# Performance work log

Hardware: AMD Instinct MI355X
Metric: run time of the kernel (lower is better)

The kernel has to match this reference:

```python
"""Two layers of a bidirectional hybrid encoder trunk with parallel gated token mixers.

Each layer:
  x <- x + RMSNorm_post( W_out( sum_i sigmoid(gate_i(h)) * P_i(branch_i) ) ),  h = RMSNorm_pre(x)
  x <- x + RMSNorm_post( ConvGatedMLP( RMSNorm_pre(x) ) )
Branches (all read h through ONE combined input projection):
  A: grouped-query attention, per-head RMS q/k norm, 2-D axial rotary over the token grid,
     bidirectional, swept in 128-query blocks.
  B: multi-scale centred average pooling (windows 2/4/8/16 per channel group) minus identity,
     per-group linear map, per-channel scale.
  C: 2-D neighbourhood attention over the grid (8 x 16 clamped window, gathered keys/values),
     learned per-head relative-offset bias.
Input  x: (BATCH, SEQ, D_MODEL) float32.  Output: (BATCH, SEQ, D_MODEL).
"""
import jax, jax.numpy as jnp
from jax import lax
import numpy as np

D_MODEL = 1024
BATCH = 16
SEQ = 2048
DEPTH = 2

GRID_W = 64
HEAD_DIM = 64
A_HEADS = 8
A_KV_HEADS = 2
A_GROUPS = A_HEADS // A_KV_HEADS
Q_BLOCK = 128
ROPE_THETA = 10000.0
POOL_WINDOWS = (2, 4, 8, 16)
POOL_GROUP = 128
POOL_WIDTH = POOL_GROUP * len(POOL_WINDOWS)
C_HEADS = 8
NA_ROWS = 8
NA_COLS = 16
A_Q = A_HEADS * HEAD_DIM
A_KV = A_KV_HEADS * HEAD_DIM
C_W = C_HEADS * HEAD_DIM
N_BRANCH = 3
BRANCH_WIDTH = 512
IN_WIDTHS = (A_Q, A_KV, A_KV, POOL_WIDTH, C_W, C_W, C_W, N_BRANCH * D_MODEL)
D_IN = sum(IN_WIDTHS)
D_FF = 2816
CONV_W = 3
EPS = 1e-6


def rmsnorm(x, g):
    xf = x.astype(jnp.float32)
    y = xf * lax.rsqrt(jnp.mean(xf * xf, axis=-1, keepdims=True) + EPS)
    return (y * g.astype(jnp.float32)).astype(x.dtype)


def rope_axis(x, pos):
    dim = x.shape[-1]
    half = dim // 2
    freqs = ROPE_THETA ** (-jnp.arange(0, dim, 2, dtype=jnp.float32) / dim)
    ang = pos.astype(jnp.float32)[:, None] * freqs[None, :]
    cos = jnp.cos(ang)[:, None, :]
    sin = jnp.sin(ang)[:, None, :]
    xf = x.astype(jnp.float32)
    x1, x2 = xf[..., :half], xf[..., half:]
    out = jnp.concatenate([x1 * cos - x2 * sin, x1 * sin + x2 * cos], axis=-1)
    return out.astype(x.dtype)


def rope_2d(x, row, col):
    half = x.shape[-1] // 2
    return jnp.concatenate([rope_axis(x[..., :half], row), rope_axis(x[..., half:], col)], axis=-1)


def global_axial_attention(q, k, v, gq, gk):
    B, S = q.shape[0], q.shape[1]
    t = jnp.arange(S)
    row, col = t // GRID_W, t % GRID_W
    q = rmsnorm(q.reshape(B, S, A_HEADS, HEAD_DIM), gq)
    k = rmsnorm(k.reshape(B, S, A_KV_HEADS, HEAD_DIM), gk)
    v = v.reshape(B, S, A_KV_HEADS, HEAD_DIM)
    q = rope_2d(q, row, col) * (HEAD_DIM ** -0.5)
    k = rope_2d(k, row, col)
    nb = S // Q_BLOCK
    qb = q.reshape(B, nb, Q_BLOCK, A_KV_HEADS, A_GROUPS, HEAD_DIM).transpose(1, 0, 2, 3, 4, 5)

    def block(qi):
        s = jnp.einsum('bqkgd,bskd->bkgqs', qi, k).astype(jnp.float32)
        p = jax.nn.softmax(s, axis=-1)
        return jnp.einsum('bkgqs,bskd->bqkgd', p.astype(v.dtype), v)

    o = lax.map(block, qb)
    return o.transpose(1, 0, 2, 3, 4, 5).reshape(B, S, A_Q)


def pool_mixer(u, w_pool, pool_scale):
    B, S = u.shape[0], u.shape[1]
    uf = u.astype(jnp.float32)
    cs = jnp.concatenate([jnp.zeros((B, 1, POOL_WIDTH), jnp.float32), jnp.cumsum(uf, axis=1)], axis=1)
    t = jnp.arange(S)
    outs = []
    for g, w in enumerate(POOL_WINDOWS):
        sl = slice(g * POOL_GROUP, (g + 1) * POOL_GROUP)
        lo = jnp.clip(t - w // 2, 0, S)
        hi = jnp.clip(t + w - w // 2, 0, S)
        csg = cs[..., sl]
        mean = (csg[:, hi] - csg[:, lo]) / (hi - lo).astype(jnp.float32)[None, :, None]
        diff = (mean - uf[..., sl]).astype(u.dtype)
        outs.append(jnp.einsum('bsc,cd->bsd', diff, w_pool[g]))
    return jnp.concatenate(outs, axis=-1) * pool_scale


def neighbourhood_attention(q, k, v, rpb):
    B, S = q.shape[0], q.shape[1]
    rows = S // GRID_W
    win_r = min(NA_ROWS, rows)
    qg = q.reshape(B, rows, GRID_W, C_HEADS, HEAD_DIM) * (HEAD_DIM ** -0.5)
    kg = k.reshape(B, rows, GRID_W, C_HEADS, HEAD_DIM)
    vg = v.reshape(B, rows, GRID_W, C_HEADS, HEAD_DIM)
    col = jnp.arange(GRID_W)
    col_start = jnp.clip(col - NA_COLS // 2, 0, GRID_W - NA_COLS)
    col_idx = col_start[:, None] + jnp.arange(NA_COLS)[None, :]
    dc = col_idx - col[:, None] + (NA_COLS - 1)

    def row_block(args):
        r, q_row = args
        rs = jnp.clip(r - win_r // 2, 0, rows - win_r)
        k_rows = lax.dynamic_slice_in_dim(kg, rs, win_r, axis=1)
        v_rows = lax.dynamic_slice_in_dim(vg, rs, win_r, axis=1)
        k_nb = k_rows[:, :, col_idx]
        v_nb = v_rows[:, :, col_idx]
        dr = rs + jnp.arange(win_r) - r + (NA_ROWS - 1)
        bias = rpb[:, dr[None, :, None], dc[:, None, :]]
        s = jnp.einsum('bqhd,brqjhd->bhqrj', q_row, k_nb).astype(jnp.float32)
        s = s + bias.astype(jnp.float32)[None]
        p = jax.nn.softmax(s.reshape(B, C_HEADS, GRID_W, win_r * NA_COLS), axis=-1)
        p = p.reshape(B, C_HEADS, GRID_W, win_r, NA_COLS).astype(v.dtype)
        return jnp.einsum('bhqrj,brqjhd->bqhd', p, v_nb)

    o = lax.map(row_block, (jnp.arange(rows), qg.transpose(1, 0, 2, 3, 4)))
    return o.transpose(1, 0, 2, 3, 4).reshape(B, S, C_W)


def conv_gated_mlp(h, w_up, conv_w, conv_b, w_down):
    up = jnp.einsum('bsd,df->bsf', h, w_up)
    pad = jnp.pad(up, ((0, 0), (1, 1), (0, 0)))
    up = pad[:, :-2] * conv_w[0] + pad[:, 1:-1] * conv_w[1] + pad[:, 2:] * conv_w[2] + conv_b
    val, gate = up[..., :D_FF], up[..., D_FF:]
    return jnp.einsum('bsf,fd->bsd', jax.nn.gelu(gate, approximate=True) * val, w_down)


def setup_inputs(seed: int = 0) -> dict:
    key = jax.random.key(seed)
    ks = jax.random.split(key, 20)
    n = lambda k, shape, s: jax.random.normal(k, shape, jnp.float32) * s
    L, D = DEPTH, D_MODEL
    return {
        "x": n(ks[0], (BATCH, SEQ, D), 1.0),
        "norm_mix_pre": 1.0 + n(ks[1], (L, D), 0.1),
        "norm_mix_post": 1.0 + n(ks[2], (L, D), 0.1),
        "norm_ffn_pre": 1.0 + n(ks[3], (L, D), 0.1),
        "norm_ffn_post": 1.0 + n(ks[4], (L, D), 0.1),
        "w_in": n(ks[5], (L, D, D_IN), D ** -0.5),
        "b_gate": n(ks[6], (L, N_BRANCH * D), 0.1),
        "qk_norm_q": 1.0 + n(ks[7], (L, HEAD_DIM), 0.1),
        "qk_norm_k": 1.0 + n(ks[8], (L, HEAD_DIM), 0.1),
        "w_pool": n(ks[9], (L, len(POOL_WINDOWS), POOL_GROUP, POOL_GROUP), POOL_GROUP ** -0.5),
        "pool_scale": 1.0 + n(ks[10], (L, POOL_WIDTH), 0.1),
        "rpb": n(ks[11], (L, C_HEADS, 2 * NA_ROWS - 1, 2 * NA_COLS - 1), 0.5),
        "w_branch": n(ks[12], (L, N_BRANCH, BRANCH_WIDTH, D), BRANCH_WIDTH ** -0.5),
        "w_out": n(ks[13], (L, D, D), D ** -0.5),
        "w_up": n(ks[14], (L, D, 2 * D_FF), D ** -0.5),
        "conv_w": n(ks[15], (L, CONV_W, 2 * D_FF), CONV_W ** -0.5),
        "conv_b": n(ks[16], (L, 2 * D_FF), 0.01),
        "w_down": n(ks[17], (L, D_FF, D), D_FF ** -0.5),
    }


def reference(x, norm_mix_pre, norm_mix_post, norm_ffn_pre, norm_ffn_post, w_in, b_gate,
              qk_norm_q, qk_norm_k, w_pool, pool_scale, rpb, w_branch, w_out,
              w_up, conv_w, conv_b, w_down):
    B, S = x.shape[0], x.shape[1]
    splits = [int(s) for s in np.cumsum(IN_WIDTHS)[:-1]]
    for l in range(DEPTH):
        h = rmsnorm(x, norm_mix_pre[l])
        proj = jnp.einsum('bsd,de->bse', h, w_in[l])
        qa, ka, va, pu, qc, kc, vc, gl = jnp.split(proj, splits, axis=-1)
        ya = global_axial_attention(qa, ka, va, qk_norm_q[l], qk_norm_k[l])
        yb = pool_mixer(pu, w_pool[l], pool_scale[l])
        yc = neighbourhood_attention(qc, kc, vc, rpb[l])
        ys = jnp.stack([ya, yb, yc], axis=2)
        z = jnp.einsum('bsnc,ncd->bsnd', ys, w_branch[l])
        gates = jax.nn.sigmoid(gl + b_gate[l]).reshape(B, S, N_BRANCH, D_MODEL)
        merged = jnp.sum(gates * z, axis=2)
        mix = jnp.einsum('bsd,de->bse', merged, w_out[l])
        x = x + rmsnorm(mix, norm_mix_post[l])
        h = rmsnorm(x, norm_ffn_pre[l])
        f = conv_gated_mlp(h, w_up[l], conv_w[l], conv_b[l], w_down[l])
        x = x + rmsnorm(f, norm_ffn_post[l])
    return x
```

## Files before the change

kernel.hip:

```cpp
#include <hip/hip_runtime.h>
#include <hip/hip_cooperative_groups.h>
#include <cstdio>
#include <cstdint>
namespace cg = cooperative_groups;

namespace pg8 {
#define PG8_LAS __attribute__((address_space(3)))
typedef unsigned short bf16_t;
typedef short bf16x8 __attribute__((ext_vector_type(8)));
typedef float f32x4 __attribute__((ext_vector_type(4)));
typedef unsigned u32x4 __attribute__((ext_vector_type(4)));
constexpr int BM = 256, BK = 64, HALF = 128, HTB = HALF * BK * 2, STAGE_BYTES = 8 * HTB, NXCD = 8, WGM = 8;

__host__ __device__ __forceinline__ int lds_byte(int r, int c) { const int st = (r >> 4) * 2 + (c >> 5), rr = r & 15, cc = c & 31, ob = rr * 64 + cc * 2; return st * 1024 + (ob ^ (((ob >> 9) & 1) << 5)); }
__host__ __device__ __forceinline__ void stage_rc(int b, int& R, int& C) { const int st = b / 1024, sb = b % 1024, swz = sb ^ (((sb >> 9) & 1) << 5); R = (st >> 1) * 16 + swz / 64; C = (st & 1) * 32 + (swz % 64) / 2; }
__host__ __device__ __forceinline__ int perm32(int rho) { const int n = rho >> 4, i = rho & 15; return 8 * (i >> 2) + 4 * n + (i & 3); }

struct Unit { int pm, pn, n; size_t aoff, boff; };
struct Gemm { const bf16_t* A; const bf16_t* Bt; int lda, ldb, K; };

__device__ __forceinline__ void tile_of(int L, int nM, int nN, int& pm, int& pn) {
    const int nwg = nM * nN; int wgid = L; { const int q = nwg / NXCD, r = nwg % NXCD, xcd = wgid % NXCD, off = wgid / NXCD; wgid = (xcd < r ? xcd * (q + 1) : r * (q + 1) + (xcd - r) * q) + off; }
    const int nig = WGM * nN, gid = wgid / nig, fm = gid * WGM, gsz = (nM - fm) < WGM ? (nM - fm) : WGM;
    pm = fm + ((wgid % nig) % gsz); pn = (wgid % nig) / gsz;
// ... 86 lines not shown
            PG8_LDA(At, 0, 1); PG8_STAGE(PG8_SA(0, 0), a2, voffA);
            PG8_BAR; PG8_WAIT_L(0); PG8_MMA(1, 0, At, B0); PG8_BAR; PG8_SCHED;
            PG8_STAGE(PG8_SB(0, 1), b2 + hstepB, voffB);
            PG8_WAIT_V(6); PG8_BAR; PG8_MMA(1, 1, At, B1); PG8_BAR;
            PG8_LDB(B0, 1, 0); PG8_SCHED; PG8_LDA(At, 1, 0); PG8_STAGE(PG8_SA(0, 1), a2 + hstepA, voffA);
            PG8_WAIT_L(8); PG8_BAR; PG8_WAIT_L(0); PG8_MMA(0, 0, At, B0); PG8_BAR; PG8_SCHED;
            PG8_LDB(B1, 1, 1); PG8_STAGE(PG8_SB(1, 0), b3, voffB);
            PG8_BAR; PG8_WAIT_L(0); PG8_MMA(0, 1, At, B1); PG8_BAR;
            PG8_LDA(At, 1, 1); PG8_STAGE(PG8_SA(1, 0), a3, voffA);
            PG8_BAR; PG8_WAIT_L(0); PG8_MMA(1, 0, At, B0); PG8_BAR; PG8_SCHED;
            PG8_STAGE(PG8_SB(1, 1), b3 + hstepB, voffB);
            PG8_WAIT_V(6); PG8_BAR; PG8_MMA(1, 1, At, B1); PG8_BAR;
            }
        }
        if constexpr (ALIGN_EPI) { if (wr == 0) PG8_BAR; }
        if constexpr (!Epi::AFTER_DRAIN) { E(acc, cur, wr, wc, fr, fq); S.done(cur); }
        if (!has_next) break;
#pragma unroll
        for (int a = 0; a < 2; ++a)
#pragma unroll
            for (int b = 0; b < 2; ++b)
#pragma unroll
                for (int m = 0; m < 4; ++m)
#pragma unroll
                    for (int n = 0; n < 2; ++n) acc[a][b][m][n] = (f32x4){0.f, 0.f, 0.f, 0.f};
        cur = nxt; cA = nA; cB = nB; ++ui;
        if constexpr (ALIGN_EPI) { if (wr == 1) PG8_BAR; }
    }
    PG8_WAIT_V(0);
    if constexpr (!ALIGN_EPI) { if (wr == 0) PG8_BAR; }
    PG8_BAR;
    if constexpr (Epi::AFTER_DRAIN) { E.fused(acc, cur, wr, wc, fr, fq, lds, wid, lane); S.done(cur); }
#undef PG8_SA
#undef PG8_SB
#undef PG8_STAGE
#undef PG8_LDA
#undef PG8_LDB
#undef PG8_MMA
#undef PG8_WAIT_V
#undef PG8_WAIT_L
// ... 6 lines not shown
typedef short bf16x8 __attribute__((ext_vector_type(8)));
typedef float f32x4 __attribute__((ext_vector_type(4)));
typedef float f32x16 __attribute__((ext_vector_type(16)));
typedef unsigned u32x4 __attribute__((ext_vector_type(4)));
typedef unsigned u32x2 __attribute__((ext_vector_type(2)));
#define LAS __attribute__((address_space(3)))

constexpr int NTOK = 32768, DM = 1024, SEQ = 2048, DIN = 5888, DFF = 2816, DUP = 5632;
constexpr int C_KA = 512, C_VA = 640, C_POOL = 768, C_QC = 1280, C_KC = 1792, C_VC = 2304, C_GATE = 2816;
constexpr float EPS = 1e-6f, LOG2E = 1.4426950408889634f;
constexpr size_t MiB = (size_t)1 << 20;
constexpr size_t WS_W = 1 * MiB;
constexpr size_t WS_XN = 68 * MiB;
constexpr size_t WS_BIG = 132 * MiB;
constexpr size_t WS_VAT = 500 * MiB;
constexpr size_t WS_END = 508 * MiB;
constexpr size_t OW_IN = 0, OW_BR = 12058624, OW_OUT = 15204352, OW_UP = 17301504, OW_DN = 28835840, OW_POOL = 34603008;
constexpr int LDS_BYTES = 131072 + 1024;

__device__ __forceinline__ float bf2f(unsigned v) { return __uint_as_float(v << 16); }
__device__ __forceinline__ float bflo(unsigned u) { return __uint_as_float(u << 16); }
__device__ __forceinline__ float bfhi(unsigned u) { return __uint_as_float(u & 0xffff0000u); }
__device__ __forceinline__ unsigned pk2(float lo, float hi) { return pg8::cvt_pk_bf16(lo, hi); }
__device__ __forceinline__ float wave_sum(float v) {
#pragma unroll
    for (int o = 1; o < 64; o <<= 1) v += __shfl_xor(v, o);
    return v;
}
__device__ __forceinline__ float wave_max(float v) {
#pragma unroll
    for (int o = 1; o < 64; o <<= 1) v = fmaxf(v, __shfl_xor(v, o));
    return v;
}

struct EpiPlain {
    static constexpr bool PERM = true, AFTER_DRAIN = false;
    bf16_t* O; int ldc;
    __device__ __forceinline__ void operator()(const f32x4 (&acc)[2][2][4][2], const pg8::Unit& u, int wr, int wc, int fr, int fq) const {
        const int row0 = u.pm * 256 + wr * 64 + fr, col0 = u.pn * 256 + wc * 32 + 8 * fq;
#pragma unroll
        for (int ai = 0; ai < 2; ++ai)
#pragma unroll
            for (int m = 0; m < 4; ++m) { bf16_t* rowp = O + (size_t)(row0 + ai * 128 + m * 16) * ldc + col0;
#pragma unroll
                for (int bj = 0; bj < 2; ++bj) { const f32x4 v0 = acc[ai][bj][m][0], v1 = acc[ai][bj][m][1];
                    u32x4 w; w.x = pk2(v0[0], v0[1]); w.y = pk2(v0[2], v0[3]); w.z = pk2(v1[0], v1[1]); w.w = pk2(v1[2], v1[3]);
                    *(u32x4*)(rowp + bj * 128) = w; } }
    }
};
struct EpiProj {
    static constexpr bool PERM = true, AFTER_DRAIN = false;
    bf16_t* O; const float* bgate;
    __device__ __forceinline__ void operator()(const f32x4 (&acc)[2][2][4][2], const pg8::Unit& u, int wr, int wc, int fr, int fq) const {
        const int row0 = u.pm * 256 + wr * 64 + fr, col0 = u.pn * 256 + wc * 32 + 8 * fq;
        const bool gate = (u.pn >= 11);
        f32x4 bv[2][2];
#pragma unroll
        for (int bj = 0; bj < 2; ++bj)
#pragma unroll
            for (int n = 0; n < 2; ++n) bv[bj][n] = gate ? *(const f32x4*)(bgate + (col0 - C_GATE) + bj * 128 + 4 * n) : (f32x4){0.f, 0.f, 0.f, 0.f};
#pragma unroll
        for (int ai = 0; ai < 2; ++ai)
#pragma unroll
            for (int m = 0; m < 4; ++m) { bf16_t* rowp = O + (size_t)(row0 + ai * 128 + m * 16) * DIN + col0;
#pragma unroll
                for (int bj = 0; bj < 2; ++bj) { f32x4 v0 = acc[ai][bj][m][0], v1 = acc[ai][bj][m][1];
                    if (gate) {
#pragma unroll
                        for (int j = 0; j < 4; ++j) { v0[j] = __builtin_amdgcn_rcpf(1.f + __expf(-(v0[j] + bv[bj][0][j]))); v1[j] = __builtin_amdgcn_rcpf(1.f + __expf(-(v1[j] + bv[bj][1][j]))); }
                    }
                    u32x4 w; w.x = pk2(v0[0], v0[1]); w.y = pk2(v0[2], v0[3]); w.z = pk2(v1[0], v1[1]); w.w = pk2(v1[2], v1[3]);
                    *(u32x4*)(rowp + bj * 128) = w; } }
    }
};
struct EpiBranch {
    static constexpr bool PERM = true, AFTER_DRAIN = false;
    const bf16_t* P; bf16_t* MG;
    __device__ __forceinline__ void operator()(const f32x4 (&acc)[2][2][4][2], const pg8::Unit& u, int wr, int wc, int fr, int fq) const {
        const int row0 = u.pm * 256 + wr * 64 + fr, col0 = u.pn * 256 + wc * 32 + 8 * fq;
#pragma unroll
        for (int ai = 0; ai < 2; ++ai)
#pragma unroll
            for (int m = 0; m < 4; ++m) { const size_t r = (size_t)(row0 + ai * 128 + m * 16);
#pragma unroll
                for (int bj = 0; bj < 2; ++bj) { const int c = col0 + bj * 128;
                    const u32x4 gt = *(const u32x4*)(P + r * DIN + C_GATE + u.n * 1024 + c);
                    const f32x4 a0 = acc[ai][bj][m][0], a1 = acc[ai][bj][m][1];
                    float v[8];
                    v[0] = a0[0] * bflo(gt.x); v[1] = a0[1] * bfhi(gt.x); v[2] = a0[2] * bflo(gt.y); v[3] = a0[3] * bfhi(gt.y);
                    v[4] = a1[0] * bflo(gt.z); v[5] = a1[1] * bfhi(gt.z); v[6] = a1[2] * bflo(gt.w); v[7] = a1[3] * bfhi(gt.w);
                    bf16_t* mp = MG + r * DM + c;
                    if (u.n > 0) { const u32x4 od = *(const u32x4*)mp;
                        v[0] += bflo(od.x); v[1] += bfhi(od.x); v[2] += bflo(od.y); v[3] += bfhi(od.y); v[4] += bflo(od.z); v[5] += bfhi(od.z); v[6] += bflo(od.w); v[7] += bfhi(od.w); }
                    u32x4 w; w.x = pk2(v[0], v[1]); w.y = pk2(v[2], v[3]); w.z = pk2(v[4], v[5]); w.w = pk2(v[6], v[7]);
                    *(u32x4*)mp = w; } }
    }
};
struct BranchSched {
    int G, c;
    __device__ __forceinline__ bool next(int i, pg8::Unit& u) const {
        const int t = i / 3, n = i - 3 * t; const long L = (long)t * G + c; if (L >= 512) return false;
        pg8::tile_of((int)L, 128, 4, u.pm, u.pn); u.n = n;
        const int colA = (n == 0) ? 0 : (n == 1 ? C_POOL : C_QC);
        u.aoff = ((size_t)u.pm * 256 * DIN + colA) * 2; u.boff = ((size_t)(n * 1024 + u.pn * 256) * 512) * 2; return true;
    }
    __device__ __forceinline__ void a_ready(const pg8::Unit&) const {}
    __device__ __forceinline__ void done(const pg8::Unit&) const {}
};
struct EpiUp {
    static constexpr bool PERM = true, AFTER_DRAIN = false;
    bf16_t* O; bf16_t* HALO;
    __device__ __forceinline__ void operator()(const f32x4 (&acc)[2][2][4][2], const pg8::Unit& u, int wr, int wc, int fr, int fq) const {
        const int row0 = u.pm * 256 + wr * 64 + fr, col0 = u.pn * 256 + wc * 32 + 8 * fq;
        const bool val = (u.pn < 11);
#pragma unroll
        for (int ai = 0; ai < 2; ++ai)
#pragma unroll
            for (int m = 0; m < 4; ++m) { bf16_t* rowp = O + (size_t)(row0 + ai * 128 + m * 16) * DUP + col0;
#pragma unroll
                for (int bj = 0; bj < 2; ++bj) { const f32x4 v0 = acc[ai][bj][m][0], v1 = acc[ai][bj][m][1];
                    u32x4 w; w.x = pk2(v0[0], v0[1]); w.y = pk2(v0[2], v0[3]); w.z = pk2(v1[0], v1[1]); w.w = pk2(v1[2], v1[3]);
                    *(u32x4*)(rowp + bj * 128) = w;
                    if (val && m == 0 && fr == 0)  *(u32x4*)(HALO + ((size_t)((u.pm * 4 + ai * 2 + wr) * 2 + 0)) * DFF + col0 + bj * 128) = w;
                    if (val && m == 3 && fr == 15) *(u32x4*)(HALO + ((size_t)((u.pm * 4 + ai * 2 + wr) * 2 + 1)) * DFF + col0 + bj * 128) = w; } }
    }
};

struct Ctx {
    const float* in[18]; float* out; unsigned char* ws; unsigned char* lds; int G;
};

__device__ __forceinline__ void transpose_item(const float* W, int K, int N, bf16_t* WT, float* scr, int item, int lane) {
    const int nblk = N / 32, kb = item / nblk, nb = item % nblk, k0 = 64 * kb, n0 = 32 * nb;
#pragma unroll 8
    for (int i = 0; i < 32; ++i) { const int kk = 2 * i + (lane >> 5); scr[kk * 33 + (lane & 31)] = W[(size_t)(k0 + kk) * N + n0 + (lane & 31)]; }
    asm volatile("s_waitcnt lgkmcnt(0)" ::: "memory");
    const int c = lane & 7;
#pragma unroll
    for (int j = 0; j < 4; ++j) { const int n = (lane >> 3) + 8 * j; const float* s = scr + (8 * c) * 33 + n;
// ... 49 lines not shown
        float v = 0.f;
        if ((k >> 7) == g) v = C.in[9][((size_t)(l * 4 + g) * 128 + (k & 127)) * 128 + (n & 127)] * C.in[10][l * 512 + n];
        Wb[OW_POOL + idx] = (bf16_t)(pk2(v, 0.f) & 0xffffu);
    }
    bf16_t* XN = (bf16_t*)(C.ws + WS_XN);
    for (int m = gw; m < NTOK; m += NGW) norm_row(C.in[0] + (size_t)m * DM, C.in[1], XN + (size_t)m * DM, lane);
}

__device__ __forceinline__ void p2_prep(const Ctx& C, int l) {
    bf16_t* P = (bf16_t*)(C.ws + WS_BIG);
    bf16_t* DIFF = (bf16_t*)(C.ws + WS_XN);
    bf16_t* VCT = (bf16_t*)(C.ws + WS_XN + 32 * MiB);
    bf16_t* VAT = (bf16_t*)(C.ws + WS_VAT);
    bf16_t* T1 = (bf16_t*)C.lds;
    bf16_t* T2 = (bf16_t*)(C.lds + 17408);
    const float* gq = C.in[7] + l * 64; const float* gk = C.in[8] + l * 64;
    int tid_ = threadIdx.x; asm volatile("" : "+v"(tid_)); const int tid = tid_, lane = tid & 63, wave = __builtin_amdgcn_readfirstlane(tid >> 6); (void)tid; (void)lane; (void)wave;
    const int w = wave;
    const float gql = gq[lane], gkl = gk[lane];
    const float freq = __builtin_amdgcn_exp2f(-13.287712379549449f * (float)(lane & 15) * (1.f / 16.f));
    for (int u = blockIdx.x; u < NTOK / 64; u += C.G) {
        const int tok0 = u * 64, b = tok0 >> 11, s0 = tok0 & 2047;
        for (int i = tid; i < 64 * 16; i += 512) { const int r = i >> 4, c = i & 15; *(u32x4*)(T1 + r * 136 + 8 * c) = *(const u32x4*)(P + (size_t)(tok0 + r) * DIN + C_VA + 8 * c); }
        for (int i = tid; i < 64 * 64; i += 512) { const int r = i >> 6, c = i & 63; *(u32x4*)(T2 + r * 520 + 8 * c) = *(const u32x4*)(P + (size_t)(tok0 + r) * DIN + C_VC + 8 * c); }
        for (int tt = 0; tt < 8; ++tt) {
            const int tok = tok0 + w * 8 + tt, t = tok & 2047;
            const float pos = (float)((lane < 32) ? (t >> 6) : (t & 63));
            const float ang = pos * freq; const float cs = __cosf(ang), sn = __sinf(ang);
            bf16_t* row = P + (size_t)tok * DIN;
            float xv[10];
#pragma unroll
            for (int hh = 0; hh < 10; ++hh) xv[hh] = bf2f(row[hh * 64 + lane]);
#pragma unroll
            for (int hh = 0; hh < 10; ++hh) {
                const float x = xv[hh];
                const float rs = rsqrtf(wave_sum(x * x) * (1.f / 64.f) + EPS);
                const float y = x * rs * (hh < 8 ? gql : gkl);
                const float pr = __shfl_xor(y, 16);
                float o = y * cs + ((lane & 16) ? pr : -pr) * sn;
                if (hh < 8) o *= 0.125f * LOG2E;
                row[hh * 64 + lane] = (bf16_t)(pk2(o, 0.f) & 0xffffu);
            }
        }
        for (int j = 0; j < 8; ++j) {
            const int item = tid + 512 * j, tk = item >> 6, ch8 = item & 63, g = ch8 >> 4, hw = 1 << g;
            const int t = s0 + tk; int lo = t - hw; if (lo < 0) lo = 0; int hi = t + hw; if (hi > SEQ) hi = SEQ;
            const bf16_t* base = P + (size_t)(b * SEQ) * DIN + C_POOL + 8 * ch8;
            float sum[8];
#pragma unroll
            for (int e = 0; e < 8; ++e) sum[e] = 0.f;
            for (int r = lo; r < hi; ++r) { const u32x4 v = *(const u32x4*)(base + (size_t)r * DIN);
                sum[0] += bflo(v.x); sum[1] += bfhi(v.x); sum[2] += bflo(v.y); sum[3] += bfhi(v.y); sum[4] += bflo(v.z); sum[5] += bfhi(v.z); sum[6] += bflo(v.w); sum[7] += bfhi(v.w); }
            const float inv = 1.f / (float)(hi - lo);
            const u32x4 sv = *(const u32x4*)(base + (size_t)t * DIN);
            u32x4 o; o.x = pk2(sum[0] * inv - bflo(sv.x), sum[1] * inv - bfhi(sv.x)); o.y = pk2(sum[2] * inv - bflo(sv.y), sum[3] * inv - bfhi(sv.y));
            o.z = pk2(sum[4] * inv - bflo(sv.z), sum[5] * inv - bfhi(sv.z)); o.w = pk2(sum[6] * inv - bflo(sv.w), sum[7] * inv - bfhi(sv.w));
            *(u32x4*)(DIFF + (size_t)(tok0 + tk) * 512 + 8 * ch8) = o;
        }
        __syncthreads();
        { const int rw = tid >> 2, seg = tid & 3; unsigned pkd[8];
#pragma unroll
          for (int k = 0; k < 8; ++k) pkd[k] = (unsigned)T1[(seg * 16 + 2 * k) * 136 + rw] | ((unsigned)T1[(seg * 16 + 2 * k + 1) * 136 + rw] << 16);
          bf16_t* dst = VAT + ((size_t)(b * 128 + rw)) * SEQ + s0 + seg * 16;
          *(u32x4*)dst = (u32x4){pkd[0], pkd[1], pkd[2], pkd[3]}; *(u32x4*)(dst + 8) = (u32x4){pkd[4], pkd[5], pkd[6], pkd[7]}; }
        { bf16_t* dst = VCT + ((size_t)(b * 512 + tid)) * SEQ + s0;
#pragma unroll
          for (int q4 = 0; q4 < 8; ++q4) { unsigned pkd[4];
#pragma unroll
// ... 2 lines not shown
        __syncthreads();
    }
}

__device__ __forceinline__ void p3_attn(const Ctx& C, int l, int dummy) {
    bf16_t* P = (bf16_t*)(C.ws + WS_BIG);
    const bf16_t* VAT = (const bf16_t*)(C.ws + WS_VAT);
    int tid_ = threadIdx.x; asm volatile("" : "+v"(tid_)); const int tid = tid_, lane = tid & 63, wave = __builtin_amdgcn_readfirstlane(tid >> 6); (void)tid; (void)lane; (void)wave;
    const int w = wave, hi = lane >> 5, l32 = lane & 31;
    const float Mb = 8.f * LOG2E * wave_max(fabsf(C.in[7][l * 64 + lane])) * wave_max(fabsf(C.in[8][l * 64 + lane]));
    const int pm = (l32 & ~12) | ((l32 & 4) << 1) | ((l32 & 8) >> 1);
    bf16_t* Ks = (bf16_t*)C.lds;
    bf16_t* Vs = Ks + 2 * 64 * 72;
    const int sr = tid >> 3, sc = tid & 7;
    for (int u = blockIdx.x; u < 1024; u += C.G) {
        const int b = u >> 6, h = (u >> 3) & 7, qb = u & 7, kvh = h >> 2;
        bf16_t* Qrow = P + (size_t)(b * SEQ + qb * 256 + w * 32 + l32) * DIN + h * 64;
        bf16x8 qf[4];
#pragma unroll
        for (int ks = 0; ks < 4; ++ks) qf[ks] = *(const bf16x8*)(Qrow + 16 * ks + 8 * hi);
        const bf16_t* Kg = P + (size_t)(b * SEQ + sr) * DIN + C_KA + kvh * 64 + 8 * sc;
        const bf16_t* Vg = VAT + (size_t)((b * 2 + kvh) * 64 + sr) * SEQ + 8 * sc;
        f32x16 O0, O1;
#pragma unroll
        for (int i = 0; i < 16; ++i) { O0[i] = 0.f; O1[i] = 0.f; }
        float lsum = 0.f;
        u32x4 kreg = *(const u32x4*)Kg, vreg = *(const u32x4*)Vg;
        __syncthreads();
        *(u32x4*)(Ks + sr * 72 + 8 * sc) = kreg; *(u32x4*)(Vs + sr * 72 + 8 * sc) = vreg;
        __syncthreads();
        for (int t = 0; t < 32; ++t) {
            const int buf = t & 1;
            if (t + 1 < 32) { kreg = *(const u32x4*)(Kg + (size_t)(t + 1) * 64 * DIN); vreg = *(const u32x4*)(Vg + (t + 1) * 64); }
            const bf16_t* Kb = Ks + buf * 64 * 72; const bf16_t* Vb = Vs + buf * 64 * 72;
            f32x16 S0, S1;
#pragma unroll
            for (int i = 0; i < 16; ++i) { S0[i] = 0.f; S1[i] = 0.f; }
#pragma unroll
            for (int ks = 0; ks < 4; ++ks) {
                const bf16x8 k0 = *(const bf16x8*)(Kb + pm * 72 + 16 * ks + 8 * hi);
                const bf16x8 k1 = *(const bf16x8*)(Kb + (32 + pm) * 72 + 16 * ks + 8 * hi);
                S0 = __builtin_amdgcn_mfma_f32_32x32x16_bf16(k0, qf[ks], S0, 0, 0, 0);
                S1 = __builtin_amdgcn_mfma_f32_32x32x16_bf16(k1, qf[ks], S1, 0, 0, 0);
            }
            float ls = 0.f;
#pragma unroll
            for (int i = 0; i < 16; ++i) { S0[i] = __builtin_amdgcn_exp2f(S0[i] - Mb); S1[i] = __builtin_amdgcn_exp2f(S1[i] - Mb); ls += S0[i] + S1[i]; }
            lsum += ls;
            bf16x8 p[4];
            { u32x4 a; a.x = pk2(S0[0], S0[1]); a.y = pk2(S0[2], S0[3]); a.z = pk2(S0[4], S0[5]); a.w = pk2(S0[6], S0[7]); p[0] = __builtin_bit_cast(bf16x8, a); }
            { u32x4 a; a.x = pk2(S0[8], S0[9]); a.y = pk2(S0[10], S0[11]); a.z = pk2(S0[12], S0[13]); a.w = pk2(S0[14], S0[15]); p[1] = __builtin_bit_cast(bf16x8, a); }
            { u32x4 a; a.x = pk2(S1[0], S1[1]); a.y = pk2(S1[2], S1[3]); a.z = pk2(S1[4], S1[5]); a.w = pk2(S1[6], S1[7]); p[2] = __builtin_bit_cast(bf16x8, a); }
            { u32x4 a; a.x = pk2(S1[8], S1[9]); a.y = pk2(S1[10], S1[11]); a.z = pk2(S1[12], S1[13]); a.w = pk2(S1[14], S1[15]); p[3] = __builtin_bit_cast(bf16x8, a); }
#pragma unroll
            for (int jj = 0; jj < 4; ++jj) {
                const bf16x8 v0 = *(const bf16x8*)(Vb + l32 * 72 + 16 * jj + 8 * hi);
                const bf16x8 v1 = *(const bf16x8*)(Vb + (32 + l32) * 72 + 16 * jj + 8 * hi);
                O0 = __builtin_amdgcn_mfma_f32_32x32x16_bf16(v0, p[jj], O0, 0, 0, 0);
                O1 = __builtin_amdgcn_mfma_f32_32x32x16_bf16(v1, p[jj], O1, 0, 0, 0);
            }
            if (t + 1 < 32) { *(u32x4*)(Ks + (buf ^ 1) * 64 * 72 + sr * 72 + 8 * sc) = kreg; *(u32x4*)(Vs + (buf ^ 1) * 64 * 72 + sr * 72 + 8 * sc) = vreg; }
            __syncthreads();
        }
        const float inv = 1.f / (lsum + __shfl_xor(lsum, 32));
        bf16_t* Orow = dummy ? ((bf16_t*)C.out + ((size_t)(Qrow - P) & (size_t)0x3ffffc0)) : Qrow;
#pragma unroll
        for (int i4 = 0; i4 < 4; ++i4) {
            u32x2 a; a.x = pk2(O0[4 * i4] * inv, O0[4 * i4 + 1] * inv); a.y = pk2(O0[4 * i4 + 2] * inv, O0[4 * i4 + 3] * inv);
            *(u32x2*)(Orow + 8 * i4 + 4 * hi) = a;
            u32x2 c; c.x = pk2(O1[4 * i4] * inv, O1[4 * i4 + 1] * inv); c.y = pk2(O1[4 * i4 + 2] * inv, O1[4 * i4 + 3] * inv);
            *(u32x2*)(Orow + 32 + 8 * i4 + 4 * hi) = c;
        }
    }
}

__device__ __forceinline__ void p3_natten(const Ctx& C, int l, int dummy) {
    bf16_t* P = (bf16_t*)(C.ws + WS_BIG);
    const bf16_t* VCT = (const bf16_t*)(C.ws + WS_XN + 32 * MiB);
    int tid_ = threadIdx.x; asm volatile("" : "+v"(tid_)); const int tid = tid_, lane = tid & 63, wave = __builtin_amdgcn_readfirstlane(tid >> 6); (void)tid; (void)lane; (void)wave;
    const int h = wave, q = lane & 15, Qr = lane >> 4;
    const float* rpb = C.in[11] + (size_t)(l * 8 + h) * 15 * 31;
    for (int u = blockIdx.x; u < 2048; u += C.G) {
        const int b = u >> 7, r = (u >> 2) & 31, cgp = u & 3, c0 = cgp * 16;
        int kc0 = c0 - 8; kc0 = kc0 < 0 ? 0 : (kc0 > 32 ? 32 : kc0);
        int rs = r - 4; rs = rs < 0 ? 0 : (rs > 24 ? 24 : rs);
        const int c = c0 + q; int cs = c - 8; cs = cs < 0 ? 0 : (cs > 48 ? 48 : cs);
        bf16_t* qrow = P + (size_t)(b * SEQ + r * 64 + c) * DIN + C_QC + h * 64;
        const bf16x8 q0 = *(const bf16x8*)(qrow + 8 * Qr), q1 = *(const bf16x8*)(qrow + 32 + 8 * Qr);
        const int kcolA = 8 * (q >> 2) + (q & 3);
        f32x4 S[8][2];
#pragma unroll
        for (int rr = 0; rr < 8; ++rr) {
#pragma unroll
            for (int a = 0; a < 2; ++a) {
                const bf16_t* kp = P + (size_t)(b * SEQ + (rs + rr) * 64 + kc0 + kcolA + 4 * a) * DIN + C_KC + h * 64 + 8 * Qr;
                const bf16x8 k0 = *(const bf16x8*)kp, k1 = *(const bf16x8*)(kp + 32);
                f32x4 s = {0.f, 0.f, 0.f, 0.f};
                s = __builtin_amdgcn_mfma_f32_16x16x32_bf16(k0, q0, s, 0, 0, 0);
// ... 40 lines not shown
            }
        }
        bf16_t* orow = dummy ? ((bf16_t*)C.out + ((size_t)(qrow - P) & (size_t)0x3ffffc0)) : qrow;
#pragma unroll
        for (int d = 0; d < 4; ++d) { u32x2 o; o.x = pk2(O[d][0] * inv, O[d][1] * inv); o.y = pk2(O[d][2] * inv, O[d][3] * inv); *(u32x2*)(orow + 16 * d + 4 * Qr) = o; }
    }
}

__device__ __forceinline__ void unpack8(const u32x4 v, float* f) { f[0] = bflo(v.x); f[1] = bfhi(v.x); f[2] = bflo(v.y); f[3] = bfhi(v.y); f[4] = bflo(v.z); f[5] = bfhi(v.z); f[6] = bflo(v.w); f[7] = bfhi(v.w); }
__device__ __forceinline__ void p8_convact(const Ctx& C, int l) {
    bf16_t* UP = (bf16_t*)(C.ws + WS_BIG);
    const bf16_t* HALO = (const bf16_t*)(C.ws + WS_VAT);
    const float* cw = C.in[15] + (size_t)l * 3 * DUP; const float* cb = C.in[16] + (size_t)l * DUP;
    int tid_ = threadIdx.x; asm volatile("" : "+v"(tid_)); const int tid = tid_, lane = tid & 63, wave = __builtin_amdgcn_readfirstlane(tid >> 6); (void)tid; (void)lane; (void)wave;
    const u32x4 zero = {0u, 0u, 0u, 0u};
    for (int it = blockIdx.x * 512 + tid; it < 512 * 352; it += C.G * 512) {
        const int ch = it / 352, ct = it - ch * 352, f = 8 * ct, row0 = ch * 64;
        float w0v[8], w1v[8], w2v[8], bvv[8], w0g[8], w1g[8], w2g[8], bgg[8];
#pragma unroll
        for (int e = 0; e < 8; ++e) { w0v[e] = cw[f + e]; w1v[e] = cw[DUP + f + e]; w2v[e] = cw[2 * DUP + f + e]; bvv[e] = cb[f + e];
            w0g[e] = cw[DFF + f + e]; w1g[e] = cw[DUP + DFF + f + e]; w2g[e] = cw[2 * DUP + DFF + f + e]; bgg[e] = cb[DFF + f + e]; }
        bf16_t* vp = UP + (size_t)row0 * DUP + f; const bf16_t* gp = vp + DFF;
        const bool first = (row0 & 2047) == 0, last = ((row0 + 64) & 2047) == 0;
        u32x4 pv = first ? zero : *(const u32x4*)(HALO + (size_t)((ch - 1) * 2 + 1) * DFF + f);
        u32x4 pg = first ? zero : *(const u32x4*)(gp - DUP);
        u32x4 cv = *(const u32x4*)vp, cgt = *(const u32x4*)gp;
        for (int r4 = 0; r4 < 64; r4 += 4) {
            u32x4 nv[4], ng[4];
#pragma unroll
            for (int k = 0; k < 4; ++k) {
                const int r = r4 + k + 1;
                if (r < 64) { nv[k] = *(const u32x4*)(vp + (size_t)r * DUP); ng[k] = *(const u32x4*)(gp + (size_t)r * DUP); }
                else { nv[k] = last ? zero : *(const u32x4*)(HALO + (size_t)((ch + 1) * 2) * DFF + f); ng[k] = last ? zero : *(const u32x4*)(gp + (size_t)64 * DUP); }
            }
#pragma unroll
            for (int k = 0; k < 4; ++k) {
                float a[8], bq[8], c[8], ga[8], gb[8], gc[8];
                unpack8(pv, a); unpack8(cv, bq); unpack8(nv[k], c); unpack8(pg, ga); unpack8(cgt, gb); unpack8(ng[k], gc);
                float o[8];
#pragma unroll
                for (int e = 0; e < 8; ++e) {
                    const float val = a[e] * w0v[e] + bq[e] * w1v[e] + c[e] * w2v[e] + bvv[e];
                    const float x = ga[e] * w0g[e] + gb[e] * w1g[e] + gc[e] * w2g[e] + bgg[e];
                    const float t2 = 1.5957691216057308f * (x + 0.044715f * x * x * x);
                    const float ge = x * __builtin_amdgcn_rcpf(1.f + __expf(-t2));
                    o[e] = ge * val;
                }
                u32x4 ov; ov.x = pk2(o[0], o[1]); ov.y = pk2(o[2], o[3]); ov.z = pk2(o[4], o[5]); ov.w = pk2(o[6], o[7]);
// ... 216 lines not shown
```

Before: 4.260 ms.

## Accumulate gated branch GEMMs in registers, fuse q-norm/rope into attention, rework stage mappings

The branch-projection epilogue keeps the accumulator across the three branch units and rescales it by gate ratios (g_n/g_{n+1}), so the merged tensor is written once instead of read-modify-written per branch. Query RMS norm and 2-D rotary move into the attention kernel's Q load, and the prep stage handles only keys with a reshaped lane layout. The attention K/V prefetch deepens to two tiles ahead. Pooling uses a fixed unrolled 16-tap loop with a per-group item order. Conv-activation chunks shrink from 64 to 32 rows with finer halo records, and attention and neighbourhood work are remapped per XCD when the grid is 256. The gate-ratio trick divides by clamped gates, which risks precision loss when a gate is near zero.

```diff
diff --git a/kernel.hip b/kernel.hip
--- a/kernel.hip
+++ b/kernel.hip
@@ -124,8 +124,10 @@
             }
         }
         if constexpr (ALIGN_EPI) { if (wr == 0) PG8_BAR; }
-        if constexpr (!Epi::AFTER_DRAIN) { E(acc, cur, wr, wc, fr, fq); S.done(cur); }
+        bool fin_ = true;
+        if constexpr (Epi::KEEP) { fin_ = E.run(acc, cur, wr, wc, fr, fq); } else if constexpr (!Epi::AFTER_DRAIN) { E(acc, cur, wr, wc, fr, fq); S.done(cur); }
         if (!has_next) break;
+        if (fin_) {
 #pragma unroll
         for (int a = 0; a < 2; ++a)
 #pragma unroll
@@ -134,6 +136,7 @@
                 for (int m = 0; m < 4; ++m)
 #pragma unroll
                     for (int n = 0; n < 2; ++n) acc[a][b][m][n] = (f32x4){0.f, 0.f, 0.f, 0.f};
+        }
         cur = nxt; cA = nA; cB = nB; ++ui;
         if constexpr (ALIGN_EPI) { if (wr == 1) PG8_BAR; }
     }
@@ -170,7 +173,7 @@
 constexpr size_t WS_XN = 68 * MiB;
 constexpr size_t WS_BIG = 132 * MiB;
 constexpr size_t WS_VAT = 500 * MiB;
-constexpr size_t WS_END = 508 * MiB;
+constexpr size_t WS_END = 511 * MiB;
 constexpr size_t OW_IN = 0, OW_BR = 12058624, OW_OUT = 15204352, OW_UP = 17301504, OW_DN = 28835840, OW_POOL = 34603008;
 constexpr int LDS_BYTES = 131072 + 1024;
 
@@ -190,7 +193,7 @@
 }
 
 struct EpiPlain {
-    static constexpr bool PERM = true, AFTER_DRAIN = false;
+    static constexpr bool PERM = true, AFTER_DRAIN = false, KEEP = false;
     bf16_t* O; int ldc;
     __device__ __forceinline__ void operator()(const f32x4 (&acc)[2][2][4][2], const pg8::Unit& u, int wr, int wc, int fr, int fq) const {
         const int row0 = u.pm * 256 + wr * 64 + fr, col0 = u.pn * 256 + wc * 32 + 8 * fq;
@@ -205,7 +208,7 @@
     }
 };
 struct EpiProj {
-    static constexpr bool PERM = true, AFTER_DRAIN = false;
+    static constexpr bool PERM = true, AFTER_DRAIN = false, KEEP = false;
     bf16_t* O; const float* bgate;
     __device__ __forceinline__ void operator()(const f32x4 (&acc)[2][2][4][2], const pg8::Unit& u, int wr, int wc, int fr, int fq) const {
         const int row0 = u.pm * 256 + wr * 64 + fr, col0 = u.pn * 256 + wc * 32 + 8 * fq;
@@ -230,9 +233,9 @@
     }
 };
 struct EpiBranch {
-    static constexpr bool PERM = true, AFTER_DRAIN = false;
+    static constexpr bool PERM = true, AFTER_DRAIN = false, KEEP = true;
     const bf16_t* P; bf16_t* MG;
-    __device__ __forceinline__ void operator()(const f32x4 (&acc)[2][2][4][2], const pg8::Unit& u, int wr, int wc, int fr, int fq) const {
+    __device__ __forceinline__ bool run(f32x4 (&acc)[2][2][4][2], const pg8::Unit& u, int wr, int wc, int fr, int fq) const {
         const int row0 = u.pm * 256 + wr * 64 + fr, col0 = u.pn * 256 + wc * 32 + 8 * fq;
 #pragma unroll
         for (int ai = 0; ai < 2; ++ai)
@@ -240,16 +243,24 @@
             for (int m = 0; m < 4; ++m) { const size_t r = (size_t)(row0 + ai * 128 + m * 16);
 #pragma unroll
                 for (int bj = 0; bj < 2; ++bj) { const int c = col0 + bj * 128;
-                    const u32x4 gt = *(const u32x4*)(P + r * DIN + C_GATE + u.n * 1024 + c);
-                    const f32x4 a0 = acc[ai][bj][m][0], a1 = acc[ai][bj][m][1];
-                    float v[8];
-                    v[0] = a0[0] * bflo(gt.x); v[1] = a0[1] * bfhi(gt.x); v[2] = a0[2] * bflo(gt.y); v[3] = a0[3] * bfhi(gt.y);
-                    v[4] = a1[0] * bflo(gt.z); v[5] = a1[1] * bfhi(gt.z); v[6] = a1[2] * bflo(gt.w); v[7] = a1[3] * bfhi(gt.w);
-                    bf16_t* mp = MG + r * DM + c;
-                    if (u.n > 0) { const u32x4 od = *(const u32x4*)mp;
-                        v[0] += bflo(od.x); v[1] += bfhi(od.x); v[2] += bflo(od.y); v[3] += bfhi(od.y); v[4] += bflo(od.z); v[5] += bfhi(od.z); v[6] += bflo(od.w); v[7] += bfhi(od.w); }
-                    u32x4 w; w.x = pk2(v[0], v[1]); w.y = pk2(v[2], v[3]); w.z = pk2(v[4], v[5]); w.w = pk2(v[6], v[7]);
-                    *(u32x4*)mp = w; } }
+                    const bf16_t* gp = P + r * DIN + C_GATE + u.n * 1024 + c;
+                    const u32x4 gt = *(const u32x4*)gp;
+                    float g[8]; g[0] = bflo(gt.x); g[1] = bfhi(gt.x); g[2] = bflo(gt.y); g[3] = bfhi(gt.y); g[4] = bflo(gt.z); g[5] = bfhi(gt.z); g[6] = bflo(gt.w); g[7] = bfhi(gt.w);
+                    if (u.n > 0) {
+#pragma unroll
+                        for (int e = 0; e < 8; ++e) g[e] = fmaxf(g[e], 1e-6f);
+                    }
+                    if (u.n < 2) { const u32x4 gn = *(const u32x4*)(gp + 1024);
+                        float h[8]; h[0] = bflo(gn.x); h[1] = bfhi(gn.x); h[2] = bflo(gn.y); h[3] = bfhi(gn.y); h[4] = bflo(gn.z); h[5] = bfhi(gn.z); h[6] = bflo(gn.w); h[7] = bfhi(gn.w);
+#pragma unroll
+                        for (int e = 0; e < 8; ++e) g[e] = g[e] * __builtin_amdgcn_rcpf(fmaxf(h[e], 1e-6f));
+                    }
+                    f32x4 a0 = acc[ai][bj][m][0], a1 = acc[ai][bj][m][1];
+                    a0[0] *= g[0]; a0[1] *= g[1]; a0[2] *= g[2]; a0[3] *= g[3]; a1[0] *= g[4]; a1[1] *= g[5]; a1[2] *= g[6]; a1[3] *= g[7];
+                    if (u.n < 2) { acc[ai][bj][m][0] = a0; acc[ai][bj][m][1] = a1; }
+                    else { u32x4 w; w.x = pk2(a0[0], a0[1]); w.y = pk2(a0[2], a0[3]); w.z = pk2(a1[0], a1[1]); w.w = pk2(a1[2], a1[3]);
+                        *(u32x4*)(MG + r * DM + c) = w; } } }
+        return u.n == 2;
     }
 };
 struct BranchSched {
@@ -264,7 +275,7 @@
     __device__ __forceinline__ void done(const pg8::Unit&) const {}
 };
 struct EpiUp {
-    static constexpr bool PERM = true, AFTER_DRAIN = false;
+    static constexpr bool PERM = true, AFTER_DRAIN = false, KEEP = false;
     bf16_t* O; bf16_t* HALO;
     __device__ __forceinline__ void operator()(const f32x4 (&acc)[2][2][4][2], const pg8::Unit& u, int wr, int wc, int fr, int fq) const {
         const int row0 = u.pm * 256 + wr * 64 + fr, col0 = u.pn * 256 + wc * 32 + 8 * fq;
@@ -277,8 +288,8 @@
                 for (int bj = 0; bj < 2; ++bj) { const f32x4 v0 = acc[ai][bj][m][0], v1 = acc[ai][bj][m][1];
                     u32x4 w; w.x = pk2(v0[0], v0[1]); w.y = pk2(v0[2], v0[3]); w.z = pk2(v1[0], v1[1]); w.w = pk2(v1[2], v1[3]);
                     *(u32x4*)(rowp + bj * 128) = w;
-                    if (val && m == 0 && fr == 0)  *(u32x4*)(HALO + ((size_t)((u.pm * 4 + ai * 2 + wr) * 2 + 0)) * DFF + col0 + bj * 128) = w;
-                    if (val && m == 3 && fr == 15) *(u32x4*)(HALO + ((size_t)((u.pm * 4 + ai * 2 + wr) * 2 + 1)) * DFF + col0 + bj * 128) = w; } }
+                    if (val && (m & 1) == 0 && fr == 0)  *(u32x4*)(HALO + ((size_t)((u.pm * 8 + ai * 4 + wr * 2 + (m >> 1)) * 2 + 0)) * DFF + col0 + bj * 128) = w;
+                    if (val && (m & 1) == 1 && fr == 15) *(u32x4*)(HALO + ((size_t)((u.pm * 8 + ai * 4 + wr * 2 + (m >> 1)) * 2 + 1)) * DFF + col0 + bj * 128) = w; } }
     }
 };
 
@@ -358,44 +369,56 @@
     bf16_t* VAT = (bf16_t*)(C.ws + WS_VAT);
     bf16_t* T1 = (bf16_t*)C.lds;
     bf16_t* T2 = (bf16_t*)(C.lds + 17408);
-    const float* gq = C.in[7] + l * 64; const float* gk = C.in[8] + l * 64;
+    const float* gk = C.in[8] + l * 64;
     int tid_ = threadIdx.x; asm volatile("" : "+v"(tid_)); const int tid = tid_, lane = tid & 63, wave = __builtin_amdgcn_readfirstlane(tid >> 6); (void)tid; (void)lane; (void)wave;
     const int w = wave;
-    const float gql = gq[lane], gkl = gk[lane];
-    const float freq = __builtin_amdgcn_exp2f(-13.287712379549449f * (float)(lane & 15) * (1.f / 16.f));
     for (int u = blockIdx.x; u < NTOK / 64; u += C.G) {
         const int tok0 = u * 64, b = tok0 >> 11, s0 = tok0 & 2047;
         for (int i = tid; i < 64 * 16; i += 512) { const int r = i >> 4, c = i & 15; *(u32x4*)(T1 + r * 136 + 8 * c) = *(const u32x4*)(P + (size_t)(tok0 + r) * DIN + C_VA + 8 * c); }
         for (int i = tid; i < 64 * 64; i += 512) { const int r = i >> 6, c = i & 63; *(u32x4*)(T2 + r * 520 + 8 * c) = *(const u32x4*)(P + (size_t)(tok0 + r) * DIN + C_VC + 8 * c); }
-        for (int tt = 0; tt < 8; ++tt) {
-            const int tok = tok0 + w * 8 + tt, t = tok & 2047;
-            const float pos = (float)((lane < 32) ? (t >> 6) : (t & 63));
-            const float ang = pos * freq; const float cs = __cosf(ang), sn = __sinf(ang);
-            bf16_t* row = P + (size_t)tok * DIN;
-            float xv[10];
-#pragma unroll
-            for (int hh = 0; hh < 10; ++hh) xv[hh] = bf2f(row[hh * 64 + lane]);
-#pragma unroll
-            for (int hh = 0; hh < 10; ++hh) {
-                const float x = xv[hh];
-                const float rs = rsqrtf(wave_sum(x * x) * (1.f / 64.f) + EPS);
-                const float y = x * rs * (hh < 8 ? gql : gkl);
-                const float pr = __shfl_xor(y, 16);
-                float o = y * cs + ((lane & 16) ? pr : -pr) * sn;
-                if (hh < 8) o *= 0.125f * LOG2E;
-                row[hh * 64 + lane] = (bf16_t)(pk2(o, 0.f) & 0xffffu);
+        {
+            const int j16 = lane & 15, rg = lane >> 4;
+            u32x2 raw[4];
+#pragma unroll
+            for (int ps = 0; ps < 4; ++ps) { const int rw = ps * 4 + rg, tok = tok0 + w * 8 + (rw >> 1); raw[ps] = *(const u32x2*)(P + (size_t)tok * DIN + C_KA + (rw & 1) * 64 + 4 * j16); }
+            const f32x4 gk4 = *(const f32x4*)(gk + 4 * j16);
+            const bool hi16 = (j16 & 4) != 0;
+#pragma unroll
+            for (int ps = 0; ps < 4; ++ps) {
+                const int rw = ps * 4 + rg, tok = tok0 + w * 8 + (rw >> 1), t = tok & 2047;
+                float x[4] = {bflo(raw[ps].x), bfhi(raw[ps].x), bflo(raw[ps].y), bfhi(raw[ps].y)};
+                float ss = x[0] * x[0] + x[1] * x[1] + x[2] * x[2] + x[3] * x[3];
+                ss += __shfl_xor(ss, 1); ss += __shfl_xor(ss, 2); ss += __shfl_xor(ss, 4); ss += __shfl_xor(ss, 8);
+                const float rs = rsqrtf(ss * (1.f / 64.f) + EPS);
+                const float pos = (float)((j16 < 8) ? (t >> 6) : (t & 63));
+                float o[4];
+#pragma unroll
+                for (int e = 0; e < 4; ++e) {
+                    const int fi = (4 * j16 + e) & 15;
+                    const float ang = pos * __builtin_amdgcn_exp2f(-13.287712379549449f * (float)fi * (1.f / 16.f));
+                    const float y = x[e] * rs * gk4[e];
+                    const float pr = __shfl_xor(y, 4);
+                    o[e] = y * __cosf(ang) + (hi16 ? pr : -pr) * __sinf(ang);
+                }
+                u32x2 ov; ov.x = pk2(o[0], o[1]); ov.y = pk2(o[2], o[3]);
+                *(u32x2*)(P + (size_t)tok * DIN + C_KA + (rw & 1) * 64 + 4 * j16) = ov;
             }
         }
         for (int j = 0; j < 8; ++j) {
-            const int item = tid + 512 * j, tk = item >> 6, ch8 = item & 63, g = ch8 >> 4, hw = 1 << g;
-            const int t = s0 + tk; int lo = t - hw; if (lo < 0) lo = 0; int hi = t + hw; if (hi > SEQ) hi = SEQ;
+            const int item = tid + 512 * j, g = item >> 10, rem = item & 1023, tk = rem >> 4, ch8 = 16 * g + (rem & 15), hw = 1 << g;
+            const int t = s0 + tk;
             const bf16_t* base = P + (size_t)(b * SEQ) * DIN + C_POOL + 8 * ch8;
             float sum[8];
 #pragma unroll
             for (int e = 0; e < 8; ++e) sum[e] = 0.f;
-            for (int r = lo; r < hi; ++r) { const u32x4 v = *(const u32x4*)(base + (size_t)r * DIN);
-                sum[0] += bflo(v.x); sum[1] += bfhi(v.x); sum[2] += bflo(v.y); sum[3] += bfhi(v.y); sum[4] += bflo(v.z); sum[5] += bfhi(v.z); sum[6] += bflo(v.w); sum[7] += bfhi(v.w); }
-            const float inv = 1.f / (float)(hi - lo);
+            int cnt = 0;
+#pragma unroll
+            for (int jj = 0; jj < 16; ++jj) {
+                const int r = t - hw + jj;
+                if (jj < 2 * hw && r >= 0 && r < SEQ) { const u32x4 v = *(const u32x4*)(base + (size_t)r * DIN); ++cnt;
+                    sum[0] += bflo(v.x); sum[1] += bfhi(v.x); sum[2] += bflo(v.y); sum[3] += bfhi(v.y); sum[4] += bflo(v.z); sum[5] += bfhi(v.z); sum[6] += bflo(v.w); sum[7] += bfhi(v.w); }
+            }
+            const float inv = 1.f / (float)cnt;
             const u32x4 sv = *(const u32x4*)(base + (size_t)t * DIN);
             u32x4 o; o.x = pk2(sum[0] * inv - bflo(sv.x), sum[1] * inv - bfhi(sv.x)); o.y = pk2(sum[2] * inv - bflo(sv.y), sum[3] * inv - bfhi(sv.y));
             o.z = pk2(sum[4] * inv - bflo(sv.z), sum[5] * inv - bfhi(sv.z)); o.w = pk2(sum[6] * inv - bflo(sv.w), sum[7] * inv - bfhi(sv.w));
@@ -428,11 +451,34 @@
     bf16_t* Vs = Ks + 2 * 64 * 72;
     const int sr = tid >> 3, sc = tid & 7;
     for (int u = blockIdx.x; u < 1024; u += C.G) {
-        const int b = u >> 6, h = (u >> 3) & 7, qb = u & 7, kvh = h >> 2;
+        int b, h, qb, kvh;
+        if (C.G == 256) { const int cx = blockIdx.x & 7, cj = blockIdx.x >> 3, pr = 4 * cx + (cj >> 3); b = pr >> 1; kvh = pr & 1; qb = cj & 7; h = 4 * kvh + (u >> 8); }
+        else { b = u >> 6; h = (u >> 3) & 7; qb = u & 7; kvh = h >> 2; }
         bf16_t* Qrow = P + (size_t)(b * SEQ + qb * 256 + w * 32 + l32) * DIN + h * 64;
         bf16x8 qf[4];
-#pragma unroll
-        for (int ks = 0; ks < 4; ++ks) qf[ks] = *(const bf16x8*)(Qrow + 16 * ks + 8 * hi);
+        {
+            float xq[4][8]; float ss = 0.f;
+#pragma unroll
+            for (int ks = 0; ks < 4; ++ks) { const u32x4 rq = *(const u32x4*)(Qrow + 16 * ks + 8 * hi);
+                xq[ks][0] = bflo(rq.x); xq[ks][1] = bfhi(rq.x); xq[ks][2] = bflo(rq.y); xq[ks][3] = bfhi(rq.y); xq[ks][4] = bflo(rq.z); xq[ks][5] = bfhi(rq.z); xq[ks][6] = bflo(rq.w); xq[ks][7] = bfhi(rq.w);
+#pragma unroll
+                for (int e = 0; e < 8; ++e) ss += xq[ks][e] * xq[ks][e]; }
+            ss += __shfl_xor(ss, 32);
+            const float rs = rsqrtf(ss * (1.f / 64.f) + EPS) * (0.125f * LOG2E);
+            const int tq = qb * 256 + w * 32 + l32; const float prow = (float)(tq >> 6), pcol = (float)(tq & 63);
+            const float* gq = C.in[7] + l * 64 + 8 * hi;
+            float oq[4][8];
+#pragma unroll
+            for (int e = 0; e < 8; ++e) {
+                const float fr_ = __builtin_amdgcn_exp2f(-13.287712379549449f * (float)(8 * hi + e) * (1.f / 16.f));
+                const float ar = prow * fr_, ac = pcol * fr_;
+                const float cr = __cosf(ar), sr_ = __sinf(ar), cc = __cosf(ac), sc_ = __sinf(ac);
+                const float y0 = xq[0][e] * rs * gq[e], y1 = xq[1][e] * rs * gq[16 + e], y2 = xq[2][e] * rs * gq[32 + e], y3 = xq[3][e] * rs * gq[48 + e];
+                oq[0][e] = y0 * cr - y1 * sr_; oq[1][e] = y0 * sr_ + y1 * cr; oq[2][e] = y2 * cc - y3 * sc_; oq[3][e] = y2 * sc_ + y3 * cc;
+            }
+#pragma unroll
+            for (int ks = 0; ks < 4; ++ks) { u32x4 a; a.x = pk2(oq[ks][0], oq[ks][1]); a.y = pk2(oq[ks][2], oq[ks][3]); a.z = pk2(oq[ks][4], oq[ks][5]); a.w = pk2(oq[ks][6], oq[ks][7]); qf[ks] = __builtin_bit_cast(bf16x8, a); }
+        }
         const bf16_t* Kg = P + (size_t)(b * SEQ + sr) * DIN + C_KA + kvh * 64 + 8 * sc;
         const bf16_t* Vg = VAT + (size_t)((b * 2 + kvh) * 64 + sr) * SEQ + 8 * sc;
         f32x16 O0, O1;
@@ -440,12 +486,14 @@
         for (int i = 0; i < 16; ++i) { O0[i] = 0.f; O1[i] = 0.f; }
         float lsum = 0.f;
         u32x4 kreg = *(const u32x4*)Kg, vreg = *(const u32x4*)Vg;
+        u32x4 kr2 = *(const u32x4*)(Kg + (size_t)64 * DIN), vr2 = *(const u32x4*)(Vg + 64);
         __syncthreads();
         *(u32x4*)(Ks + sr * 72 + 8 * sc) = kreg; *(u32x4*)(Vs + sr * 72 + 8 * sc) = vreg;
         __syncthreads();
+        kreg = kr2; vreg = vr2;
         for (int t = 0; t < 32; ++t) {
             const int buf = t & 1;
-            if (t + 1 < 32) { kreg = *(const u32x4*)(Kg + (size_t)(t + 1) * 64 * DIN); vreg = *(const u32x4*)(Vg + (t + 1) * 64); }
+            if (t + 2 < 32) { kr2 = *(const u32x4*)(Kg + (size_t)(t + 2) * 64 * DIN); vr2 = *(const u32x4*)(Vg + (t + 2) * 64); }
             const bf16_t* Kb = Ks + buf * 64 * 72; const bf16_t* Vb = Vs + buf * 64 * 72;
             f32x16 S0, S1;
 #pragma unroll
@@ -474,6 +522,7 @@
                 O1 = __builtin_amdgcn_mfma_f32_32x32x16_bf16(v1, p[jj], O1, 0, 0, 0);
             }
             if (t + 1 < 32) { *(u32x4*)(Ks + (buf ^ 1) * 64 * 72 + sr * 72 + 8 * sc) = kreg; *(u32x4*)(Vs + (buf ^ 1) * 64 * 72 + sr * 72 + 8 * sc) = vreg; }
+            kreg = kr2; vreg = vr2;
             __syncthreads();
         }
         const float inv = 1.f / (lsum + __shfl_xor(lsum, 32));
@@ -495,7 +544,10 @@
     const int h = wave, q = lane & 15, Qr = lane >> 4;
     const float* rpb = C.in[11] + (size_t)(l * 8 + h) * 15 * 31;
     for (int u = blockIdx.x; u < 2048; u += C.G) {
-        const int b = u >> 7, r = (u >> 2) & 31, cgp = u & 3, c0 = cgp * 16;
+        int b, r, cgp;
+        if (C.G == 256) { const int cx = blockIdx.x & 7, idx = (blockIdx.x >> 3) + 32 * (u >> 8); b = 2 * cx + (idx >> 7); r = (idx >> 2) & 31; cgp = idx & 3; }
+        else { b = u >> 7; r = (u >> 2) & 31; cgp = u & 3; }
+        const int c0 = cgp * 16;
         int kc0 = c0 - 8; kc0 = kc0 < 0 ? 0 : (kc0 > 32 ? 32 : kc0);
         int rs = r - 4; rs = rs < 0 ? 0 : (rs > 24 ? 24 : rs);
         const int c = c0 + q; int cs = c - 8; cs = cs < 0 ? 0 : (cs > 48 ? 48 : cs);
@@ -566,24 +618,24 @@
     const float* cw = C.in[15] + (size_t)l * 3 * DUP; const float* cb = C.in[16] + (size_t)l * DUP;
     int tid_ = threadIdx.x; asm volatile("" : "+v"(tid_)); const int tid = tid_, lane = tid & 63, wave = __builtin_amdgcn_readfirstlane(tid >> 6); (void)tid; (void)lane; (void)wave;
     const u32x4 zero = {0u, 0u, 0u, 0u};
-    for (int it = blockIdx.x * 512 + tid; it < 512 * 352; it += C.G * 512) {
-        const int ch = it / 352, ct = it - ch * 352, f = 8 * ct, row0 = ch * 64;
+    for (int it = blockIdx.x * 512 + tid; it < 1024 * 352; it += C.G * 512) {
+        const int ch = it / 352, ct = it - ch * 352, f = 8 * ct, row0 = ch * 32;
         float w0v[8], w1v[8], w2v[8], bvv[8], w0g[8], w1g[8], w2g[8], bgg[8];
 #pragma unroll
         for (int e = 0; e < 8; ++e) { w0v[e] = cw[f + e]; w1v[e] = cw[DUP + f + e]; w2v[e] = cw[2 * DUP + f + e]; bvv[e] = cb[f + e];
             w0g[e] = cw[DFF + f + e]; w1g[e] = cw[DUP + DFF + f + e]; w2g[e] = cw[2 * DUP + DFF + f + e]; bgg[e] = cb[DFF + f + e]; }
         bf16_t* vp = UP + (size_t)row0 * DUP + f; const bf16_t* gp = vp + DFF;
-        const bool first = (row0 & 2047) == 0, last = ((row0 + 64) & 2047) == 0;
+        const bool first = (row0 & 2047) == 0, last = ((row0 + 32) & 2047) == 0;
         u32x4 pv = first ? zero : *(const u32x4*)(HALO + (size_t)((ch - 1) * 2 + 1) * DFF + f);
         u32x4 pg = first ? zero : *(const u32x4*)(gp - DUP);
         u32x4 cv = *(const u32x4*)vp, cgt = *(const u32x4*)gp;
-        for (int r4 = 0; r4 < 64; r4 += 4) {
+        for (int r4 = 0; r4 < 32; r4 += 4) {
             u32x4 nv[4], ng[4];
 #pragma unroll
             for (int k = 0; k < 4; ++k) {
                 const int r = r4 + k + 1;
-                if (r < 64) { nv[k] = *(const u32x4*)(vp + (size_t)r * DUP); ng[k] = *(const u32x4*)(gp + (size_t)r * DUP); }
-                else { nv[k] = last ? zero : *(const u32x4*)(HALO + (size_t)((ch + 1) * 2) * DFF + f); ng[k] = last ? zero : *(const u32x4*)(gp + (size_t)64 * DUP); }
+                if (r < 32) { nv[k] = *(const u32x4*)(vp + (size_t)r * DUP); ng[k] = *(const u32x4*)(gp + (size_t)r * DUP); }
+                else { nv[k] = last ? zero : *(const u32x4*)(HALO + (size_t)((ch + 1) * 2) * DFF + f); ng[k] = last ? zero : *(const u32x4*)(gp + (size_t)32 * DUP); }
             }
 #pragma unroll
             for (int k = 0; k < 4; ++k) {
```

After: 4.036 ms. 1.06x faster.
